# Optimization experiments

Measured on AMD Instinct MI355X. Metric: run time of the kernel, lower is better.

## Reference

```python
"""Two layers of a hybrid causal decoder trunk.

Each layer: macaron half-step SwiGLU FFN -> parallel token-mixing sub-layer
(sliding-window GQA with attention sinks | LongNet-style dilated attention
groups | cross-attention into memory tokens), merged by per-channel sigmoid
gates and one output projection -> second macaron half-step SwiGLU FFN.
Every sub-layer is wrapped in sandwich RMSNorm (pre and post); the post-norm
output is added to the residual (the FFNs with weight 1/2).
A single T5 relative-position bias table (32 causal log buckets, per head) is
shared by all layers and added to both self-attention mixers.

Inputs:  x (BATCH, SEQ, D_MODEL) float32, mem (BATCH, MEM_LEN, D_MODEL) float32
Output:  (BATCH, SEQ, D_MODEL)
"""
import math
import jax, jax.numpy as jnp
from jax import lax
import numpy as np

D_MODEL = 1024
BATCH = 4
SEQ = 8192
DEPTH = 2

HEAD_DIM = 64
SWA_HEADS = 6
SWA_KV_HEADS = 2
SWA_GROUP = SWA_HEADS // SWA_KV_HEADS
SWA_WINDOW = 128
DIL_WINDOWS = (128, 512, 2048)
DIL_RATES = (1, 4, 16)
DIL_GROUPS = 3
DIL_HEADS_PER_GROUP = 2
DIL_HEADS = DIL_GROUPS * DIL_HEADS_PER_GROUP
MEM_HEADS = 4
MEM_LEN = 256
N_BUCKETS = 32
MAX_DISTANCE = 2048
SELF_HEADS = SWA_HEADS + DIL_HEADS
FFN_DIM = 2816
BLOCK = 128
N_BRANCH = 3
N_SANDWICH = 6
EPS = 1e-6

A_Q = SWA_HEADS * HEAD_DIM
A_KV = SWA_KV_HEADS * HEAD_DIM
B_W = DIL_HEADS * HEAD_DIM
C_W = MEM_HEADS * HEAD_DIM
P_IN = A_Q + 2 * A_KV + 3 * B_W + C_W


def rms_norm(x, gain):
    x32 = x.astype(jnp.float32)
    y = x32 * lax.rsqrt(jnp.mean(x32 * x32, axis=-1, keepdims=True) + EPS)
    return (y * gain.astype(jnp.float32)).astype(x.dtype)


def swiglu(x, w_in, w_out):
    a, b = jnp.split(x @ w_in, 2, axis=-1)
    return (jax.nn.silu(a) * b) @ w_out


def t5_bucket(dist):
    """Causal T5 bucketing of non-negative distances into N_BUCKETS."""
    max_exact = N_BUCKETS // 2
    d = jnp.maximum(dist, 1).astype(jnp.float32)
    large = max_exact + (jnp.log(d / max_exact) / math.log(MAX_DISTANCE / max_exact)
                         * (N_BUCKETS - max_exact)).astype(jnp.int32)
    large = jnp.minimum(large, N_BUCKETS - 1)
    return jnp.where(dist < max_exact, dist, large)


def band_distance():
    """Query-row minus key-col distance inside a (BLOCK, 2*BLOCK) band, clipped >= 0."""
    row = jnp.arange(BLOCK)[:, None]
    col = jnp.arange(2 * BLOCK)[None, :]
    return jnp.maximum(row + BLOCK - col, 0)


def band_mask(n_blocks, max_dist):
    row = jnp.arange(BLOCK)[:, None]
    col = jnp.arange(2 * BLOCK)[None, :]
    dist = row + BLOCK - col
    key_pos = jnp.arange(n_blocks)[:, None, None] * BLOCK - BLOCK + col[None]
    return ((dist >= 0) & (dist <= max_dist))[None] & (key_pos >= 0)


def key_windows(t):
    """(N, L, H, hd) -> (N, nb, 2*BLOCK, H, hd): previous + current key block."""
    n, l = t.shape[:2]
    nb = l // BLOCK
    tp = jnp.pad(t, ((0, 0), (BLOCK, 0), (0, 0), (0, 0))).reshape(n, nb + 1, BLOCK, *t.shape[2:])
    return jnp.concatenate([tp[:, :-1], tp[:, 1:]], axis=2)


def banded_attention(q, k, v, bias, max_dist, sink):
    """Causal banded attention over distances 0..max_dist (max_dist <= BLOCK).
    q: (N, L, Hk, G, hd); k, v: (N, L, Hk, hd); bias: (Hk, G, BLOCK, 2*BLOCK);
    sink: (Hk, G) per-head sink logit or None.
    Returns out (N, L, Hk, G, hd) and log-denominator (N, L, Hk, G)."""
    n, l, hk, g, hd = q.shape
    nb = l // BLOCK
    qb = q.reshape(n, nb, BLOCK, hk, g, hd)
    kw = key_windows(k)
    vw = key_windows(v)
    s = jnp.einsum('nbqhgd,nbkhd->nbhgqk', qb, kw,
                   preferred_element_type=jnp.float32) * (hd ** -0.5) + bias
    mask = band_mask(nb, max_dist)[None, :, None, None]
    s = jnp.where(mask, s, -jnp.inf)
    m = jnp.max(s, axis=-1)
    if sink is not None:
        sink32 = sink.astype(jnp.float32)[None, None, :, :, None]
        m = jnp.maximum(m, sink32)
    p = jnp.exp(s - m[..., None])
    denom = jnp.sum(p, axis=-1)
    if sink is not None:
        denom = denom + jnp.exp(sink32 - m)
    o = jnp.einsum('nbhgqk,nbkhd->nbqhgd', p, vw.astype(jnp.float32))
    o = o / jnp.moveaxis(denom, -1, 2)[..., None]
    lse = jnp.moveaxis(m + jnp.log(denom), -1, 2)
    return o.reshape(n, l, hk, g, hd), lse.reshape(n, l, hk, g)


def dilated_group(q, k, v, rate, window, bias):
    """Causal dilated attention: keys at distances 0, r, 2r, ..., window.
    Keys are gathered by stride (residue classes mod r), then banded attention
    runs over each strided subsequence. q, k, v: (B, S, H, hd)."""
    b, s, h, hd = q.shape
    l = s // rate
    lp = -(-l // BLOCK) * BLOCK

    def to_sub(t):
        t = t.reshape(b, l, rate, h, hd).transpose(0, 2, 1, 3, 4).reshape(b * rate, l, h, hd)
        return jnp.pad(t, ((0, 0), (0, lp - l), (0, 0), (0, 0)))

    o, lse = banded_attention(to_sub(q)[:, :, :, None], to_sub(k), to_sub(v),
                              bias, window // rate, None)
    o = o[:, :l, :, 0].reshape(b, rate, l, h, hd).transpose(0, 2, 1, 3, 4).reshape(b, s, h, hd)
    lse = lse[:, :l, :, 0].reshape(b, rate, l, h).transpose(0, 2, 1, 3).reshape(b, s, h)
    return o, lse


def mixing_sublayer(h, mem, bias_a, bias_b, mem_gain, w_in, sinks, w_mem_kv,
                    w_gate, b_gate, w_br_a, w_br_b, w_br_c, w_o):
    b, s, _ = h.shape
    z = h @ w_in
    qa, ka, va, qb, kb, vb, qc = jnp.split(
        z, np.cumsum([A_Q, A_KV, A_KV, B_W, B_W, B_W])[:].tolist(), axis=-1)

    oa, _ = banded_attention(
        qa.reshape(b, s, SWA_KV_HEADS, SWA_GROUP, HEAD_DIM),
        ka.reshape(b, s, SWA_KV_HEADS, HEAD_DIM),
        va.reshape(b, s, SWA_KV_HEADS, HEAD_DIM),
        bias_a, SWA_WINDOW - 1, sinks.reshape(SWA_KV_HEADS, SWA_GROUP))
    oa = oa.reshape(b, s, A_Q).astype(h.dtype)

    qb = qb.reshape(b, s, DIL_GROUPS, DIL_HEADS_PER_GROUP, HEAD_DIM)
    kb = kb.reshape(b, s, DIL_GROUPS, DIL_HEADS_PER_GROUP, HEAD_DIM)
    vb = vb.reshape(b, s, DIL_GROUPS, DIL_HEADS_PER_GROUP, HEAD_DIM)
    outs, lses = [], []
    for gi in range(DIL_GROUPS):
        o_g, l_g = dilated_group(qb[:, :, gi], kb[:, :, gi], vb[:, :, gi],
                                 DIL_RATES[gi], DIL_WINDOWS[gi], bias_b[gi])
        outs.append(o_g)
        lses.append(l_g)
    o_stack = jnp.stack(outs, axis=2)
    alpha = jax.nn.softmax(jnp.stack(lses, axis=2), axis=2)
    ob = (o_stack * alpha[..., None]).reshape(b, s, B_W).astype(h.dtype)

    mh = rms_norm(mem, mem_gain)
    kc, vc = jnp.split(mh @ w_mem_kv, 2, axis=-1)
    kc = kc.reshape(b, MEM_LEN, MEM_HEADS, HEAD_DIM)
    vc = vc.reshape(b, MEM_LEN, MEM_HEADS, HEAD_DIM)
    qc = qc.reshape(b, s, MEM_HEADS, HEAD_DIM)
    sc = jnp.einsum('bshd,bmhd->bhsm', qc, kc,
                    preferred_element_type=jnp.float32) * (HEAD_DIM ** -0.5)
    pc = jax.nn.softmax(sc, axis=-1)
    oc = jnp.einsum('bhsm,bmhd->bshd', pc, vc.astype(jnp.float32))
    oc = oc.reshape(b, s, C_W).astype(h.dtype)

    gates = jax.nn.sigmoid(h @ w_gate + b_gate.reshape(-1)).reshape(b, s, N_BRANCH, D_MODEL)
    merged = (gates[:, :, 0] * (oa @ w_br_a)
              + gates[:, :, 1] * (ob @ w_br_b)
              + gates[:, :, 2] * (oc @ w_br_c))
    return merged @ w_o


def setup_inputs(seed: int = 0) -> dict:
    key = jax.random.key(seed)
    ks = jax.random.split(key, 20)
    f32 = jnp.float32

    def nrm(k, shape, fan_in):
        return jax.random.normal(k, shape, f32) * (fan_in ** -0.5)

    return {
        "x": jax.random.normal(ks[0], (BATCH, SEQ, D_MODEL), f32),
        "mem": jax.random.normal(ks[1], (BATCH, MEM_LEN, D_MODEL), f32),
        "rel_bias": 0.5 * jax.random.normal(ks[2], (N_BUCKETS, SELF_HEADS), f32),
        "norm_gain": 1.0 + 0.05 * jax.random.normal(ks[3], (DEPTH, N_SANDWICH, D_MODEL), f32),
        "mem_norm_gain": 1.0 + 0.05 * jax.random.normal(ks[4], (DEPTH, D_MODEL), f32),
        "w_ffn1_in": nrm(ks[5], (DEPTH, D_MODEL, 2 * FFN_DIM), D_MODEL),
        "w_ffn1_out": nrm(ks[6], (DEPTH, FFN_DIM, D_MODEL), FFN_DIM),
        "w_in": nrm(ks[7], (DEPTH, D_MODEL, P_IN), D_MODEL),
        "sinks": 0.5 * jax.random.normal(ks[8], (DEPTH, SWA_HEADS), f32),
        "w_mem_kv": nrm(ks[9], (DEPTH, D_MODEL, 2 * C_W), D_MODEL),
        "w_gate": nrm(ks[10], (DEPTH, D_MODEL, N_BRANCH * D_MODEL), D_MODEL),
        "b_gate": 0.01 * jax.random.normal(ks[11], (DEPTH, N_BRANCH, D_MODEL), f32),
        "w_br_a": nrm(ks[12], (DEPTH, A_Q, D_MODEL), A_Q),
        "w_br_b": nrm(ks[13], (DEPTH, B_W, D_MODEL), B_W),
        "w_br_c": nrm(ks[14], (DEPTH, C_W, D_MODEL), C_W),
        "w_o": nrm(ks[15], (DEPTH, D_MODEL, D_MODEL), D_MODEL),
        "w_ffn2_in": nrm(ks[16], (DEPTH, D_MODEL, 2 * FFN_DIM), D_MODEL),
        "w_ffn2_out": nrm(ks[17], (DEPTH, FFN_DIM, D_MODEL), FFN_DIM),
    }


def reference(x, mem, rel_bias, norm_gain, mem_norm_gain, w_ffn1_in, w_ffn1_out,
              w_in, sinks, w_mem_kv, w_gate, b_gate, w_br_a, w_br_b, w_br_c, w_o,
              w_ffn2_in, w_ffn2_out):
    table = rel_bias.astype(jnp.float32)
    dist = band_distance()
    bias_a = table[t5_bucket(dist)][..., :SWA_HEADS].transpose(2, 0, 1)
    bias_a = bias_a.reshape(SWA_KV_HEADS, SWA_GROUP, BLOCK, 2 * BLOCK)
    bias_b = []
    for gi in range(DIL_GROUPS):
        h0 = SWA_HEADS + gi * DIL_HEADS_PER_GROUP
        bg = table[t5_bucket(dist * DIL_RATES[gi])][..., h0:h0 + DIL_HEADS_PER_GROUP]
        bias_b.append(bg.transpose(2, 0, 1)[:, None])

    for l in range(DEPTH):
        g = norm_gain[l]
        x = x + 0.5 * rms_norm(swiglu(rms_norm(x, g[0]), w_ffn1_in[l], w_ffn1_out[l]), g[1])
        y = mixing_sublayer(rms_norm(x, g[2]), mem, bias_a, bias_b, mem_norm_gain[l],
                            w_in[l], sinks[l], w_mem_kv[l], w_gate[l], b_gate[l],
                            w_br_a[l], w_br_b[l], w_br_c[l], w_o[l])
        x = x + rms_norm(y, g[3])
        x = x + 0.5 * rms_norm(swiglu(rms_norm(x, g[4]), w_ffn2_in[l], w_ffn2_out[l]), g[5])
    return x
```

## Files before the change

kernel.hip:

```cpp
#include <hip/hip_runtime.h>
#include <hip/hip_cooperative_groups.h>
#include <cstdio>
#include <cstdint>
namespace cg = cooperative_groups;

#ifndef ONE_LAUNCH
#define ONE_LAUNCH 1
#endif

#define LAS __attribute__((address_space(3)))
#define GAS __attribute__((address_space(1)))

namespace pg8 {
#define PG8_LAS __attribute__((address_space(3)))
typedef unsigned short bf16_t;
typedef short bf16x8 __attribute__((ext_vector_type(8)));
typedef float f32x4 __attribute__((ext_vector_type(4)));
typedef unsigned u32x4 __attribute__((ext_vector_type(4)));
constexpr int BM = 256, BK = 64, HALF = 128, HTB = HALF * BK * 2  , STAGE_BYTES = 8 * HTB, NXCD = 8, WGM = 8;

__host__ __device__ __forceinline__ int lds_byte(int r, int c) { const int st = (r >> 4) * 2 + (c >> 5), rr = r & 15, cc = c & 31, ob = rr * 64 + cc * 2; return st * 1024 + (ob ^ (((ob >> 9) & 1) << 5)); }
__host__ __device__ __forceinline__ void stage_rc(int b, int& R, int& C) { const int st = b / 1024, sb = b % 1024, swz = sb ^ (((sb >> 9) & 1) << 5); R = (st >> 1) * 16 + swz / 64; C = (st & 1) * 32 + (swz % 64) / 2; }
__host__ __device__ __forceinline__ int perm32(int rho) { const int n = rho >> 4, i = rho & 15; return 8 * (i >> 2) + 4 * n + (i & 3); }

struct Unit { int pm, pn; };
struct Gemm { const bf16_t* A; const bf16_t* Bt; int M, N, K, lda; };

struct StaticOrder {
    int nM, nN, nwg, G, c;
    __host__ __device__ void init(int M, int N, int G_, int c_) { nM = M / BM; nN = N / BM; nwg = nM * nN; G = G_; c = c_; }
    __host__ __device__ bool next(int i, Unit& u) const {
        const long L = (long)i * G + c; if (L >= nwg) return false;
        int wgid = (int)L; { const int q = nwg / NXCD, r = nwg % NXCD, xcd = wgid % NXCD, off = wgid / NXCD; wgid = (xcd < r ? xcd * (q + 1) : r * (q + 1) + (xcd - r) * q) + off; }
        const int nig = WGM * nN, gid = wgid / nig, fm = gid * WGM, gsz = (nM - fm) < WGM ? (nM - fm) : WGM;
        u.pm = fm + ((wgid % nig) % gsz); u.pn = (wgid % nig) / gsz; return true;
    }
    __device__ __forceinline__ void a_ready(const Unit&) const {}
    __device__ __forceinline__ void done(const Unit&) const {}
};

typedef float f32x2_t __attribute__((ext_vector_type(2)));
typedef __bf16 bf16x2_t __attribute__((ext_vector_type(2)));
__device__ __forceinline__ unsigned cvt_pk_bf16(float lo, float hi) { f32x2_t v = {lo, hi}; bf16x2_t b = __builtin_convertvector(v, bf16x2_t); return __builtin_bit_cast(unsigned, b); }
__device__ __forceinline__ float bf_lo(unsigned w) { return __uint_as_float(w << 16); }
__device__ __forceinline__ float bf_hi(unsigned w) { return __uint_as_float(w & 0xffff0000u); }
__device__ __forceinline__ float sigmoid_f(float v) { return __builtin_amdgcn_rcpf(1.0f + __builtin_amdgcn_exp2f(-1.4426950408889634f * v)); }

template <int MODE> struct Epi {
    static constexpr bool PERM = true, AFTER_DRAIN = false;
    bf16_t* O; int ldc; const float* bias; const bf16_t* G; int ldg; int accum;
    __device__ __forceinline__ void operator()(const f32x4 (&acc)[2][2][4][2], const Unit& u, int wr, int wc, int fr, int fq) const {
        const int row0 = u.pm * BM + wr * 64 + fr;
        if constexpr (MODE == 1) {
            const int col0 = u.pn * HALF + wc * 32 + 8 * fq;
#pragma unroll
            for (int ai = 0; ai < 2; ++ai)
#pragma unroll
                for (int m = 0; m < 4; ++m) {
                    bf16_t* rowp = O + (size_t)(row0 + ai * HALF + m * 16) * ldc + col0;
                    float h[8];
#pragma unroll
                    for (int n = 0; n < 2; ++n)
#pragma unroll
                        for (int e = 0; e < 4; ++e) { const float a = acc[ai][0][m][n][e], b = acc[ai][1][m][n][e]; h[n * 4 + e] = a * sigmoid_f(a) * b; }
                    u32x4 w; w.x = cvt_pk_bf16(h[0], h[1]); w.y = cvt_pk_bf16(h[2], h[3]); w.z = cvt_pk_bf16(h[4], h[5]); w.w = cvt_pk_bf16(h[6], h[7]);
                    *(u32x4*)rowp = w;
                }
        } else {
            const int col0 = u.pn * BM + wc * 32 + 8 * fq;
#pragma unroll
            for (int bj = 0; bj < 2; ++bj) {
                const int c = col0 + bj * HALF;
                f32x4 bv0 = (f32x4){0.f, 0.f, 0.f, 0.f}, bv1 = bv0;
                if constexpr (MODE == 2) { bv0 = *(const f32x4*)(bias + c); bv1 = *(const f32x4*)(bias + c + 4); }
#pragma unroll
                for (int ai = 0; ai < 2; ++ai)
#pragma unroll
                    for (int m = 0; m < 4; ++m) {
                        const size_t row = (size_t)(row0 + ai * HALF + m * 16);
                        f32x4 v0 = acc[ai][bj][m][0], v1 = acc[ai][bj][m][1];
                        if constexpr (MODE == 2) {
                            v0 = v0 + bv0; v1 = v1 + bv1;
#pragma unroll
                            for (int e = 0; e < 4; ++e) { v0[e] = sigmoid_f(v0[e]); v1[e] = sigmoid_f(v1[e]); }
                        }
                        if constexpr (MODE == 3) {
                            const u32x4 g = *(const u32x4*)(G + row * ldg + c);
                            v0[0] *= bf_lo(g.x); v0[1] *= bf_hi(g.x); v0[2] *= bf_lo(g.y); v0[3] *= bf_hi(g.y);
                            v1[0] *= bf_lo(g.z); v1[1] *= bf_hi(g.z); v1[2] *= bf_lo(g.w); v1[3] *= bf_hi(g.w);
                            if (accum) {
                                const u32x4 pv = *(const u32x4*)(O + row * ldc + c);
                                v0[0] += bf_lo(pv.x); v0[1] += bf_hi(pv.x); v0[2] += bf_lo(pv.y); v0[3] += bf_hi(pv.y);
                                v1[0] += bf_lo(pv.z); v1[1] += bf_hi(pv.z); v1[2] += bf_lo(pv.w); v1[3] += bf_hi(pv.w);
                            }
                        }
                        u32x4 w; w.x = cvt_pk_bf16(v0[0], v0[1]); w.y = cvt_pk_bf16(v0[2], v0[3]); w.z = cvt_pk_bf16(v1[0], v1[1]); w.w = cvt_pk_bf16(v1[2], v1[3]);
                        *(u32x4*)(O + row * ldc + c) = w;
                    }
            }
        }
    }
};

template <class Epi, class Sched, bool ALIGN_EPI = true>
__device__ __forceinline__ void gemm_phase(PG8_LAS unsigned char* lds, const Gemm g, const Sched& S, const Epi& E, const int tid) {
    const int wid = __builtin_amdgcn_readfirstlane(tid >> 6), lane = tid & 63, wr = wid >> 2, wc = wid & 3, fr = lane & 15, fq = lane >> 4;
    const int K = g.K, nt = K / BK, lda = g.lda;
    unsigned voffA[2], voffB[2];
#pragma unroll
    for (int i = 0; i < 2; ++i) { int R, C; stage_rc(tid * 16 + i * 8192, R, C); const int Rb = Epi::PERM ? ((R & ~31) + perm32(R & 31)) : R;
        voffA[i] = (unsigned)(R * lda + C) * 2u; voffB[i] = (unsigned)(Rb * K + C) * 2u; }
    const size_t kstep = (size_t)(BK * 2);
    const size_t hstepA = (size_t)HALF * lda * 2, hstepB = (size_t)HALF * K * 2;
    const size_t tstepA = 2 * hstepA, tstepB = 2 * hstepB;
    const unsigned ldsw = (unsigned)wid * 1024u;
    const int aoff = lds_byte(wr * 64 + fr, fq * 8), boff = lds_byte(wc * 32 + fr, fq * 8);
#define PG8_SA(b, h) (((b) * 2 + (h)) * HTB)
#define PG8_SB(b, h) ((4 + (b) * 2 + (h)) * HTB)
#define PG8_STAGE(bufoff, gbase, voff) do { _Pragma("unroll") for (int _i = 0; _i < 2; ++_i) \
        __builtin_amdgcn_global_load_lds((const unsigned*)((const char*)(gbase) + (voff)[_i]), (PG8_LAS unsigned*)(lds + (bufoff) + ldsw + _i * 8192), 16, 0, 0); } while (0)
#define PG8_LDA(dst, b, h) do { _Pragma("unroll") for (int m = 0; m < 4; ++m) _Pragma("unroll") for (int k = 0; k < 2; ++k) dst[m][k] = *(const PG8_LAS bf16x8*)(lds + PG8_SA(b, h) + aoff + m * 2048 + k * 1024); } while (0)
#define PG8_LDB(dst, b, h) do { _Pragma("unroll") for (int n = 0; n < 2; ++n) _Pragma("unroll") for (int k = 0; k < 2; ++k) dst[n][k] = *(const PG8_LAS bf16x8*)(lds + PG8_SB(b, h) + boff + n * 2048 + k * 1024); } while (0)
#define PG8_MMA(ai, bj, At, Bt) do { __builtin_amdgcn_s_setprio(1); _Pragma("unroll") for (int m = 0; m < 4; ++m) _Pragma("unroll") for (int n = 0; n < 2; ++n) _Pragma("unroll") for (int k = 0; k < 2; ++k) \
        acc[ai][bj][m][n] = __builtin_amdgcn_mfma_f32_16x16x32_bf16(Bt[n][k], At[m][k], acc[ai][bj][m][n], 0, 0, 0); __builtin_amdgcn_s_setprio(0); } while (0)
#define PG8_WAIT_V(n) asm volatile("s_waitcnt vmcnt(" #n ")" ::: "memory")
#define PG8_WAIT_L(n) asm volatile("s_waitcnt lgkmcnt(" #n ")" ::: "memory")
#define PG8_BAR __builtin_amdgcn_s_barrier()
#define PG8_SCHED __builtin_amdgcn_sched_barrier(0)
    Unit cur, nxt; int ui = 0;
    if (!S.next(0, cur)) return;
    f32x4 acc[2][2][4][2];
#pragma unroll
    for (int a = 0; a < 2; ++a)
#pragma unroll
        for (int b = 0; b < 2; ++b)
#pragma unroll
            for (int m = 0; m < 4; ++m)
#pragma unroll
                for (int n = 0; n < 2; ++n) acc[a][b][m][n] = (f32x4){0.f, 0.f, 0.f, 0.f};
    bf16x8 At[4][2], B0[2][2], B1[2][2];
    const char* cA = (const char*)g.A + (size_t)cur.pm * tstepA; const char* cB = (const char*)g.Bt + (size_t)cur.pn * tstepB;
    S.a_ready(cur);
    PG8_STAGE(PG8_SB(0, 0), cB, voffB); PG8_STAGE(PG8_SB(0, 1), cB + hstepB, voffB); PG8_STAGE(PG8_SA(0, 0), cA, voffA); PG8_STAGE(PG8_SA(0, 1), cA + hstepA, voffA);
    if (wr == 1) PG8_BAR;
    PG8_WAIT_V(2); PG8_BAR;
    PG8_STAGE(PG8_SB(1, 0), cB + kstep, voffB); PG8_STAGE(PG8_SA(1, 0), cA + kstep, voffA); PG8_STAGE(PG8_SB(1, 1), cB + hstepB + kstep, voffB);
    PG8_WAIT_V(6); PG8_BAR;
    for (;;) {
        const bool has_next = S.next(ui + 1, nxt);
        const char* nA = has_next ? (const char*)g.A + (size_t)nxt.pm * tstepA : cA; const char* nB = has_next ? (const char*)g.Bt + (size_t)nxt.pn * tstepB : cB;
        for (int t = 0; t < nt; t += 2) {
            const bool last = (t == nt - 2);
            const char* a1 = cA + (size_t)(t + 1) * kstep;
            const char* a2 = last ? nA : cA + (size_t)(t + 2) * kstep; const char* b2 = last ? nB : cB + (size_t)(t + 2) * kstep;
            const char* a3 = a2 + kstep; const char* b3 = b2 + kstep;
            if (last && has_next) S.a_ready(nxt);
            PG8_LDB(B0, 0, 0); PG8_LDB(B1, 0, 1); PG8_SCHED; PG8_LDA(At, 0, 0); PG8_STAGE(PG8_SA(1, 1), a1 + hstepA, voffA);
            PG8_WAIT_V(8); PG8_WAIT_L(0); PG8_BAR; PG8_MMA(0, 0, At, B0); PG8_MMA(0, 1, At, B1); PG8_BAR; PG8_SCHED;
            PG8_LDA(At, 0, 1); PG8_STAGE(PG8_SB(0, 0), b2, voffB); PG8_STAGE(PG8_SB(0, 1), b2 + hstepB, voffB); PG8_STAGE(PG8_SA(0, 0), a2, voffA);
            PG8_WAIT_V(8); PG8_WAIT_L(0); PG8_BAR; PG8_MMA(1, 0, At, B0); PG8_MMA(1, 1, At, B1); PG8_BAR; PG8_SCHED;
            PG8_LDB(B0, 1, 0); PG8_LDB(B1, 1, 1); PG8_SCHED; PG8_LDA(At, 1, 0); PG8_STAGE(PG8_SA(0, 1), a2 + hstepA, voffA);
            PG8_WAIT_V(8); PG8_WAIT_L(0); PG8_BAR; PG8_MMA(0, 0, At, B0); PG8_MMA(0, 1, At, B1); PG8_BAR; PG8_SCHED;
            PG8_LDA(At, 1, 1); PG8_STAGE(PG8_SB(1, 0), b3, voffB); PG8_STAGE(PG8_SB(1, 1), b3 + hstepB, voffB); PG8_STAGE(PG8_SA(1, 0), a3, voffA);
            PG8_WAIT_V(8); PG8_WAIT_L(0); PG8_BAR; PG8_MMA(1, 0, At, B0); PG8_MMA(1, 1, At, B1); PG8_BAR; PG8_SCHED;
        }
        if constexpr (ALIGN_EPI) { if (wr == 0) PG8_BAR; }
        E(acc, cur, wr, wc, fr, fq); S.done(cur);
        if (!has_next) break;
#pragma unroll
        for (int a = 0; a < 2; ++a)
#pragma unroll
            for (int b = 0; b < 2; ++b)
#pragma unroll
                for (int m = 0; m < 4; ++m)
#pragma unroll
                    for (int n = 0; n < 2; ++n) acc[a][b][m][n] = (f32x4){0.f, 0.f, 0.f, 0.f};
        cur = nxt; cA = nA; cB = nB; ++ui;
        if constexpr (ALIGN_EPI) { if (wr == 1) PG8_BAR; }
    }
    PG8_WAIT_V(0);
    if constexpr (!ALIGN_EPI) { if (wr == 0) PG8_BAR; }
    PG8_BAR;
#undef PG8_SA
#undef PG8_SB
#undef PG8_STAGE
#undef PG8_LDA
#undef PG8_LDB
#undef PG8_MMA
#undef PG8_WAIT_V
#undef PG8_WAIT_L
#undef PG8_BAR
#undef PG8_SCHED
}
}

typedef unsigned short bf16;
typedef short bf16x8 __attribute__((ext_vector_type(8)));
typedef float f32x4 __attribute__((ext_vector_type(4)));
typedef float f32x16 __attribute__((ext_vector_type(16)));
typedef unsigned v4u __attribute__((ext_vector_type(4)));
typedef unsigned v2u __attribute__((ext_vector_type(2)));

constexpr int DM = 1024, NBATCH = 4, SEQ = 8192, MTOK = NBATCH * SEQ, FFN = 2816, PIN = 2048, NGATE = 3072, MEMLEN = 256, MEMROWS = NBATCH * MEMLEN;
constexpr int NWAVES = 8;
constexpr float EPSN = 1e-6f;
constexpr float LOG2E = 1.4426950408889634f, LN2 = 0.6931471805599453f;
constexpr float C2 = 0.125f * LOG2E;

constexpr size_t MiB = (size_t)1 << 20;
constexpr size_t WS_WB = 1 * MiB, WS_KVMEM = 49 * MiB, WS_MH = 50 * MiB, WS_LSE = 52 * MiB, WS_XN = 54 * MiB, WS_R = 118 * MiB;
constexpr size_t WS_H = WS_R, WS_YF = WS_R + 176 * MiB;
constexpr size_t WS_Z = WS_R, WS_GATES = WS_R + 128 * MiB, WS_OALL = WS_R + 320 * MiB, WS_MERGED = WS_R, WS_YM = WS_R + 64 * MiB;
constexpr size_t WS_END = WS_R + 384 * MiB;
constexpr size_t WO_F1IN = 0, WO_F1OUT = 5767168, WO_WIN = 8650752, WO_WGATE = 10747904, WO_BRA = 13893632, WO_BRB = 14286848, WO_BRC = 14680064,
                 WO_WO = 14942208, WO_F2IN = 15990784, WO_F2OUT = 21757952, WO_MEMKV = 24641536;
constexpr int RING_BYTES = 131072, LUT_OFF = RING_BYTES, LUT_PITCH = 132, LDS_BYTES = 147456;

struct Params { const float* in[18]; float* out; unsigned char* ws; int ph_lo, ph_hi, coop, pad; };

#define LDS_WAIT() asm volatile("s_waitcnt lgkmcnt(0)" ::: "memory")
__device__ __forceinline__ unsigned pk2(float lo, float hi) { return pg8::cvt_pk_bf16(lo, hi); }
__device__ __forceinline__ float wave_sum(float v) {
#pragma unroll
    for (int o = 1; o < 64; o <<= 1) v += __shfl_xor(v, o);
    return v;
}

__device__ __forceinline__ void transpose_item(const float* W, int K, int N, bf16* WT, int k0, int n0, int rowbase, LAS float* scr, int lane) {
#pragma unroll 8
    for (int i = 0; i < 32; ++i) { const int kk = 2 * i + (lane >> 5); scr[kk * 33 + (lane & 31)] = W[(size_t)(k0 + kk) * N + n0 + (lane & 31)]; }
    LDS_WAIT(); asm volatile("" ::: "memory");
    const int c = lane & 7;
#pragma unroll
    for (int j = 0; j < 4; ++j) { const int n = (lane >> 3) + 8 * j; const LAS float* s = scr + (8 * c) * 33 + n;
        v4u o; o.x = pk2(s[0 * 33], s[1 * 33]); o.y = pk2(s[2 * 33], s[3 * 33]); o.z = pk2(s[4 * 33], s[5 * 33]); o.w = pk2(s[6 * 33], s[7 * 33]);
        *(v4u*)(WT + (size_t)(rowbase + n) * K + k0 + 8 * c) = o; }
    LDS_WAIT(); asm volatile("" ::: "memory");
}
__device__ __forceinline__ void tr_plain(const float* W, int K, int N, bf16* WT, int r, LAS float* scr, int lane) {
    const int nblk = N / 32, kb = r / nblk, nb = r % nblk;
    transpose_item(W, K, N, WT, 64 * kb, 32 * nb, 32 * nb, scr, lane);
}
__device__ __forceinline__ void tr_ffnin(const float* W, bf16* WT, int r, LAS float* scr, int lane) {
    const int nblk = (2 * FFN) / 32, kb = r / nblk, nb = r % nblk, n0 = 32 * nb;
    const int isb = n0 >= FFN ? 1 : 0, j = n0 - isb * FFN;
    const int rowbase = (j >> 7) * 256 + isb * 128 + (j & 127);
    transpose_item(W, DM, 2 * FFN, WT, 64 * kb, n0, rowbase, scr, lane);
}

__device__ __forceinline__ void convert_weights(const Params& p, int l, bf16* WB, LAS unsigned char* lds, int gw, int ngw, int wave, int lane) {
    LAS float* scr = (LAS float*)(lds + wave * 16384);
    constexpr int I_FIN = 16 * 176, I_FOUT = 44 * 32, I_WIN = 16 * 64, I_WG = 16 * 96, I_BRA = 6 * 32, I_BRC = 4 * 32, I_WO = 16 * 32, I_MKV = 16 * 16;
    constexpr int NITEMS = 2 * I_FIN + 2 * I_FOUT + I_WIN + I_WG + 2 * I_BRA + I_BRC + I_WO + I_MKV;
    const float* f1in = p.in[5] + (size_t)l * DM * 2 * FFN; const float* f1out = p.in[6] + (size_t)l * FFN * DM;
    const float* win = p.in[7] + (size_t)l * DM * PIN; const float* wmkv = p.in[9] + (size_t)l * DM * 512;
    const float* wgate = p.in[10] + (size_t)l * DM * NGATE;
    const float* bra = p.in[12] + (size_t)l * 384 * DM; const float* brb = p.in[13] + (size_t)l * 384 * DM; const float* brc = p.in[14] + (size_t)l * 256 * DM;
    const float* wo = p.in[15] + (size_t)l * DM * DM; const float* f2in = p.in[16] + (size_t)l * DM * 2 * FFN; const float* f2out = p.in[17] + (size_t)l * FFN * DM;
    for (int it = gw; it < NITEMS; it += ngw) {
        int r = it;
        if (r < I_FIN) { tr_ffnin(f1in, WB + WO_F1IN, r, scr, lane); continue; } r -= I_FIN;
        if (r < I_FIN) { tr_ffnin(f2in, WB + WO_F2IN, r, scr, lane); continue; } r -= I_FIN;
        if (r < I_FOUT) { tr_plain(f1out, FFN, DM, WB + WO_F1OUT, r, scr, lane); continue; } r -= I_FOUT;
        if (r < I_FOUT) { tr_plain(f2out, FFN, DM, WB + WO_F2OUT, r, scr, lane); continue; } r -= I_FOUT;
        if (r < I_WIN) { tr_plain(win, DM, PIN, WB + WO_WIN, r, scr, lane); continue; } r -= I_WIN;
        if (r < I_WG) { tr_plain(wgate, DM, NGATE, WB + WO_WGATE, r, scr, lane); continue; } r -= I_WG;
        if (r < I_BRA) { tr_plain(bra, 384, DM, WB + WO_BRA, r, scr, lane); continue; } r -= I_BRA;
        if (r < I_BRA) { tr_plain(brb, 384, DM, WB + WO_BRB, r, scr, lane); continue; } r -= I_BRA;
        if (r < I_BRC) { tr_plain(brc, 256, DM, WB + WO_BRC, r, scr, lane); continue; } r -= I_BRC;
        if (r < I_WO) { tr_plain(wo, DM, DM, WB + WO_WO, r, scr, lane); continue; } r -= I_WO;
        tr_plain(wmkv, DM, 512, WB + WO_MEMKV, r, scr, lane);
    }
}

__device__ __forceinline__ void row_pass(const float* xin, const bf16* y, const float* gpost, float scale, float* xout, const float* gpre, bf16* xn, int lane) {
    const f32x4* xr = (const f32x4*)xin + lane;
    f32x4 v[4];
#pragma unroll
    for (int j = 0; j < 4; ++j) v[j] = xr[64 * j];
    if (y) {
        const v2u* yr = (const v2u*)y + lane;
        f32x4 yv[4]; float ss = 0.f;
#pragma unroll
        for (int j = 0; j < 4; ++j) { const v2u w = yr[64 * j]; yv[j] = (f32x4){pg8::bf_lo(w.x), pg8::bf_hi(w.x), pg8::bf_lo(w.y), pg8::bf_hi(w.y)};
            ss += (yv[j].x * yv[j].x + yv[j].y * yv[j].y) + (yv[j].z * yv[j].z + yv[j].w * yv[j].w); }
        const float rs = scale / sqrtf(wave_sum(ss) * (1.f / DM) + EPSN);
#pragma unroll
        for (int j = 0; j < 4; ++j) { const f32x4 g = ((const f32x4*)gpost)[lane + 64 * j]; v[j] = v[j] + yv[j] * g * rs; }
    }
    if (xout) {
        f32x4* xo = (f32x4*)xout + lane;
#pragma unroll
        for (int j = 0; j < 4; ++j) xo[64 * j] = v[j];
    }
    if (xn) {
        float s2 = 0.f;
#pragma unroll
        for (int j = 0; j < 4; ++j) s2 += (v[j].x * v[j].x + v[j].y * v[j].y) + (v[j].z * v[j].z + v[j].w * v[j].w);
        const float rstd = 1.f / sqrtf(wave_sum(s2) * (1.f / DM) + EPSN);
        v2u* o8 = (v2u*)xn + lane;
#pragma unroll
        for (int j = 0; j < 4; ++j) { const f32x4 g = ((const f32x4*)gpre)[lane + 64 * j]; const f32x4 t = v[j] * g * rstd;
            v2u w; w.x = pk2(t.x, t.y); w.y = pk2(t.z, t.w); o8[64 * j] = w; }
    }
}

__device__ __forceinline__ int crow(int r, int hi) { return (r & 3) + 8 * (r >> 2) + 4 * hi; }
#define MFMA32(a, b, c) __builtin_amdgcn_mfma_f32_32x32x16_bf16((a), (b), (c), 0, 0, 0)

template <bool MASKED>
__device__ __forceinline__ void attn_wave(const bf16* qp, long qstep, const bf16* kp, long kstep, const bf16* vp, long vstep, bf16* op, long ostep,
                                          float* lsep, long lsestep, int i0, int t_lo, int t_hi, int maxd, const LAS float* lut, float m0, float l0, int lane) {
    const int q = lane & 31, hi = lane >> 5, qi = i0 + q;
    bf16x8 qf[4];
    { const bf16* qrow = qp + (long)qi * qstep + 8 * hi;
#pragma unroll
      for (int d0 = 0; d0 < 4; ++d0) qf[d0] = *(const bf16x8*)(qrow + 16 * d0); }
    float m = m0, l = (hi == 0) ? l0 : 0.f;
    f32x16 o0, o1;
#pragma unroll
    for (int r = 0; r < 16; ++r) { o0[r] = 0.f; o1[r] = 0.f; }
    for (int t = t_lo; t <= t_hi; ++t) {
        const int kv0 = 32 * t;
        bf16x8 kf[4];
        { const bf16* krow = kp + (long)(kv0 + q) * kstep + 8 * hi;
#pragma unroll
          for (int d0 = 0; d0 < 4; ++d0) kf[d0] = *(const bf16x8*)(krow + 16 * d0); }
        f32x16 p;
#pragma unroll
        for (int r = 0; r < 16; ++r) p[r] = 0.f;
#pragma unroll
        for (int d0 = 0; d0 < 4; ++d0) p = MFMA32(kf[d0], qf[d0], p);
        float tmax = -INFINITY;
#pragma unroll
        for (int r = 0; r < 16; ++r) {
            float s = p[r] * C2;
            if (MASKED) {
                const int dist = qi - (kv0 + crow(r, hi));
                const bool ok = (dist >= 0) && (dist <= maxd);
                const int di = dist < 0 ? 0 : (dist > 128 ? 128 : dist);
                s += lut[di];
                s = ok ? s : -INFINITY;
            }
            p[r] = s; tmax = fmaxf(tmax, s);
        }
        tmax = fmaxf(tmax, __shfl_xor(tmax, 32));
        const float mn = fmaxf(m, tmax);
        const float sc = __builtin_amdgcn_exp2f(m - mn);
        m = mn; l *= sc;
#pragma unroll
        for (int r = 0; r < 16; ++r) { o0[r] *= sc; o1[r] *= sc; }
        float ps = 0.f;
#pragma unroll
        for (int r = 0; r < 16; ++r) { const float e = __builtin_amdgcn_exp2f(p[r] - mn); p[r] = e; ps += e; }
        l += ps;
        v4u pw0, pw1;
        pw0.x = pk2(p[0], p[1]); pw0.y = pk2(p[2], p[3]); pw0.z = pk2(p[4], p[5]); pw0.w = pk2(p[6], p[7]);
        pw1.x = pk2(p[8], p[9]); pw1.y = pk2(p[10], p[11]); pw1.z = pk2(p[12], p[13]); pw1.w = pk2(p[14], p[15]);
        const bf16x8 pb0 = __builtin_bit_cast(bf16x8, pw0), pb1 = __builtin_bit_cast(bf16x8, pw1);
#pragma unroll
        for (int s = 0; s < 2; ++s) {
#pragma unroll
            for (int db = 0; db < 2; ++db) {
                bf16x8 va;
#pragma unroll
                for (int j = 0; j < 8; ++j) { const int kk = kv0 + 16 * s + 8 * (j >> 2) + 4 * hi + (j & 3); va[j] = (short)vp[(long)kk * vstep + 32 * db + q]; }
                if (db == 0) o0 = MFMA32(va, s == 0 ? pb0 : pb1, o0); else o1 = MFMA32(va, s == 0 ? pb0 : pb1, o1);
            }
        }
    }
    l += __shfl_xor(l, 32);
    const float inv = 1.f / l;
    bf16* orow = op + (long)qi * ostep + 4 * hi;
#pragma unroll
    for (int g = 0; g < 4; ++g) {
        v2u w0, w1;
        w0.x = pk2(o0[4 * g] * inv, o0[4 * g + 1] * inv); w0.y = pk2(o0[4 * g + 2] * inv, o0[4 * g + 3] * inv);
        w1.x = pk2(o1[4 * g] * inv, o1[4 * g + 1] * inv); w1.y = pk2(o1[4 * g + 2] * inv, o1[4 * g + 3] * inv);
        *(v2u*)(orow + 8 * g) = w0; *(v2u*)(orow + 32 + 8 * g) = w1;
    }
    if (lsep && hi == 0) lsep[(long)qi * lsestep] = m * LN2 + logf(l);
}

struct Job { int mode; const bf16* A; int lda; const bf16* Bt; int M, N, K; bf16* O; int ldc; const float* bias; const bf16* G; int ldg; int accum; };

__device__ __forceinline__ void run_job(const Job& J, LAS unsigned char* lds, int G, int bid, int tid) {
    pg8::Gemm g{J.A, J.Bt, J.M, J.N, J.K, J.lda};
    pg8::StaticOrder S; S.init(J.M, J.N, G, bid);
    if (J.mode == 0) { pg8::Epi<0> E{J.O, J.ldc, J.bias, J.G, J.ldg, J.accum}; pg8::gemm_phase<pg8::Epi<0>, pg8::StaticOrder, true>(lds, g, S, E, tid); }
    else if (J.mode == 1) { pg8::Epi<1> E{J.O, J.ldc, J.bias, J.G, J.ldg, J.accum}; pg8::gemm_phase<pg8::Epi<1>, pg8::StaticOrder, true>(lds, g, S, E, tid); }
    else if (J.mode == 2) { pg8::Epi<2> E{J.O, J.ldc, J.bias, J.G, J.ldg, J.accum}; pg8::gemm_phase<pg8::Epi<2>, pg8::StaticOrder, true>(lds, g, S, E, tid); }
    else { pg8::Epi<3> E{J.O, J.ldc, J.bias, J.G, J.ldg, J.accum}; pg8::gemm_phase<pg8::Epi<3>, pg8::StaticOrder, true>(lds, g, S, E, tid); }
}

__global__ void __launch_bounds__(NWAVES * 64, 2) mega_fwd(Params p) {
    extern __shared__ __attribute__((aligned(16))) unsigned char lds_raw[];
    LAS unsigned char* lds = (LAS unsigned char*)lds_raw;
    const int G = gridDim.x, bid = blockIdx.x;
    LAS float* lut = (LAS float*)(lds + LUT_OFF);
    const float* rel_bias = p.in[2];
    const int tid = threadIdx.x;

    for (int i = tid; i < 12 * 129; i += NWAVES * 64) {
        const int h = i / 129, dist = i % 129;
        const int rate = h < 8 ? 1 : (h < 10 ? 4 : 16);
        const int d = dist * rate;
        int bucket;
        if (d < 16) bucket = d;
        else { const float fd = (float)d; int large = 16 + (int)(logf(fd / 16.0f) / 4.852030263919617f * 16.0f); bucket = large < 31 ? large : 31; }
        lut[h * LUT_PITCH + dist] = rel_bias[bucket * 12 + h] * LOG2E;
    }
    __syncthreads();

    cg::grid_group grid = cg::this_grid();
    for (int ph = p.ph_lo; ph < p.ph_hi; ++ph) {
        int tidv = threadIdx.x; asm volatile("" : "+v"(tidv));
        const int lane = tidv & 63, wave = __builtin_amdgcn_readfirstlane(tidv >> 6);
        const int gw = bid * NWAVES + wave, ngw = G * NWAVES;
        unsigned char* ws = p.ws; asm volatile("" : "+s"(ws));
        float* out = p.out; asm volatile("" : "+s"(out));
        bf16* WB = (bf16*)(ws + WS_WB); bf16* KVMEM = (bf16*)(ws + WS_KVMEM); bf16* MH = (bf16*)(ws + WS_MH); float* LSE = (float*)(ws + WS_LSE);
        bf16* XN = (bf16*)(ws + WS_XN); bf16* H = (bf16*)(ws + WS_H); bf16* YF = (bf16*)(ws + WS_YF); bf16* Z = (bf16*)(ws + WS_Z);
        bf16* GATES = (bf16*)(ws + WS_GATES); bf16* OALL = (bf16*)(ws + WS_OALL); bf16* MERGED = (bf16*)(ws + WS_MERGED); bf16* YM = (bf16*)(ws + WS_YM);
        const float* x_in = p.in[0]; const float* mem = p.in[1]; const float* norm_gain = p.in[3]; const float* mem_gain = p.in[4];
        const float* sinks = p.in[8]; const float* b_gate = p.in[11];
        if (ph == 0) {
            convert_weights(p, 0, WB, lds, gw, ngw, wave, lane);
            for (int m = gw; m < MEMROWS; m += ngw) row_pass(mem + (size_t)m * DM, nullptr, nullptr, 0.f, nullptr, mem_gain, MH + (size_t)m * DM, lane);
            for (int m = gw; m < MTOK; m += ngw) row_pass(x_in + (size_t)m * DM, nullptr, nullptr, 0.f, nullptr, norm_gain, XN + (size_t)m * DM, lane);
        } else {
            const int l = (ph - 1) / 12, lp = (ph - 1) % 12;
            const float* gn = norm_gain + (size_t)l * 6 * DM;
            if (lp == 0 || lp == 1 || lp == 2 || lp == 3 || lp == 6 || lp == 7 || lp == 9 || lp == 10) {
                const int njobs = (lp == 3) ? 2 : (lp == 6 ? 3 : 1);
                for (int j = 0; j < njobs; ++j) {
                    Job J; J.bias = nullptr; J.G = nullptr; J.ldg = 0; J.accum = 0; J.M = MTOK;
                    if (lp == 0 || lp == 9) { J.mode = 1; J.A = XN; J.lda = DM; J.K = DM; J.Bt = WB + (lp == 0 ? WO_F1IN : WO_F2IN); J.N = 2 * FFN; J.O = H; J.ldc = FFN; }
                    else if (lp == 1 || lp == 10) { J.mode = 0; J.A = H; J.lda = FFN; J.K = FFN; J.Bt = WB + (lp == 1 ? WO_F1OUT : WO_F2OUT); J.N = DM; J.O = YF; J.ldc = DM; }
                    else if (lp == 2) { J.mode = 0; J.A = MH; J.lda = DM; J.K = DM; J.Bt = WB + WO_MEMKV; J.M = MEMROWS; J.N = 512; J.O = KVMEM; J.ldc = 512; }
                    else if (lp == 3) {
                        if (j == 0) { J.mode = 0; J.A = XN; J.lda = DM; J.K = DM; J.Bt = WB + WO_WIN; J.N = PIN; J.O = Z; J.ldc = PIN; }
                        else { J.mode = 2; J.A = XN; J.lda = DM; J.K = DM; J.Bt = WB + WO_WGATE; J.N = NGATE; J.O = GATES; J.ldc = NGATE; J.bias = b_gate + (size_t)l * NGATE; }
                    }
                    else if (lp == 6) {
                        J.mode = 3; J.lda = DM; J.N = DM; J.O = MERGED; J.ldc = DM; J.ldg = NGATE; J.accum = j > 0 ? 1 : 0;
                        if (j == 0) { J.A = OALL; J.K = 384; J.Bt = WB + WO_BRA; J.G = GATES; }
                        else if (j == 1) { J.A = OALL + 384; J.K = 384; J.Bt = WB + WO_BRB; J.G = GATES + DM; }
                        else { J.A = OALL + 768; J.K = 256; J.Bt = WB + WO_BRC; J.G = GATES + 2 * DM; }
                    }
                    else { J.mode = 0; J.A = MERGED; J.lda = DM; J.K = DM; J.Bt = WB + WO_WO; J.N = DM; J.O = YM; J.ldc = DM; }
                    run_job(J, lds, G, bid, tidv);
                }
            }
            if (lp == 2) {
                const float* xin = (l == 0) ? x_in : out;
                for (int m = gw; m < MTOK; m += ngw) row_pass(xin + (size_t)m * DM, YF + (size_t)m * DM, gn + 1 * DM, 0.5f, out + (size_t)m * DM, gn + 2 * DM, XN + (size_t)m * DM, lane);
            } else if (lp == 4) {
                for (int tk = gw; tk < 6144; tk += ngw) {
                    const int sl = tk & 255, b = (tk >> 8) & 3, hd = tk >> 10;
                    const int gi = hd >> 1, sh = 2 * gi;
                    const int spr = 256 >> sh;
                    const int rho = sl / spr, i0 = 32 * (sl % spr);
                    const long row0 = (long)b * SEQ + rho, st = 1L << sh;
                    const int t_hi = i0 >> 5, t_lo = t_hi >= 4 ? t_hi - 4 : 0;
                    attn_wave<true>(Z + row0 * PIN + 640 + hd * 64, st * PIN, Z + row0 * PIN + 1024 + hd * 64, st * PIN, Z + row0 * PIN + 1408 + hd * 64, st * PIN,
                                    OALL + row0 * DM + 384 + hd * 64, st * DM, LSE + row0 * 6 + hd, st * 6, i0, t_lo, t_hi, 128, lut + (6 + hd) * LUT_PITCH, -1e30f, 0.f, lane);
                }
            } else if (lp == 5) {
                for (int tk = gw; tk < 6144; tk += ngw) {
                    const int sl = tk & 255, bh = tk >> 8, b = bh / 6, h = bh % 6, kvh = h / 3;
                    const int i0 = 32 * sl; const long row0 = (long)b * SEQ;
                    const int t_hi = sl, t_lo = t_hi >= 4 ? t_hi - 4 : 0;
                    attn_wave<true>(Z + row0 * PIN + h * 64, PIN, Z + row0 * PIN + 384 + kvh * 64, PIN, Z + row0 * PIN + 512 + kvh * 64, PIN,
                                    OALL + row0 * DM + h * 64, DM, nullptr, 0, i0, t_lo, t_hi, 127, lut + h * LUT_PITCH, sinks[l * 6 + h] * LOG2E, 1.f, lane);
                }
                for (int tk = gw; tk < 4096; tk += ngw) {
                    const int sl = tk & 255, bh = tk >> 8, b = bh >> 2, h = bh & 3;
                    const long row0 = (long)b * SEQ;
                    attn_wave<false>(Z + row0 * PIN + 1792 + h * 64, PIN, KVMEM + (long)b * MEMLEN * 512 + h * 64, 512, KVMEM + (long)b * MEMLEN * 512 + 256 + h * 64, 512,
                                     OALL + row0 * DM + 768 + h * 64, DM, nullptr, 0, 32 * sl, 0, 7, 0, lut, -1e30f, 0.f, lane);
                }
                for (int idx = bid * (NWAVES * 64) + tidv; idx < MTOK * 48; idx += G * NWAVES * 64) {
                    const int t = idx / 48, c = idx % 48, head = c >> 3, hg = head & 1;
                    const float* ls = LSE + (size_t)t * 6;
                    const float a0 = ls[hg], a1 = ls[2 + hg], a2 = ls[4 + hg], mine = ls[head];
                    const float mx = fmaxf(a0, fmaxf(a1, a2));
                    const float den = __expf(a0 - mx) + __expf(a1 - mx) + __expf(a2 - mx);
                    const float alpha = __expf(mine - mx) / den;
                    v4u* pp = (v4u*)(OALL + (size_t)t * DM + 384 + c * 8);
                    const v4u w = *pp; v4u o;
                    o.x = pk2(pg8::bf_lo(w.x) * alpha, pg8::bf_hi(w.x) * alpha); o.y = pk2(pg8::bf_lo(w.y) * alpha, pg8::bf_hi(w.y) * alpha);
                    o.z = pk2(pg8::bf_lo(w.z) * alpha, pg8::bf_hi(w.z) * alpha); o.w = pk2(pg8::bf_lo(w.w) * alpha, pg8::bf_hi(w.w) * alpha);
                    *pp = o;
                }
            } else if (lp == 8) {
                for (int m = gw; m < MTOK; m += ngw) row_pass(out + (size_t)m * DM, YM + (size_t)m * DM, gn + 3 * DM, 1.0f, out + (size_t)m * DM, gn + 4 * DM, XN + (size_t)m * DM, lane);
            } else if (lp == 11) {
                const bool more = (l == 0);
                for (int m = gw; m < MTOK; m += ngw) row_pass(out + (size_t)m * DM, YF + (size_t)m * DM, gn + 5 * DM, 0.5f, out + (size_t)m * DM,
                                                                more ? norm_gain + 6 * DM : nullptr, more ? XN + (size_t)m * DM : nullptr, lane);
                if (more) {
                    convert_weights(p, 1, WB, lds, gw, ngw, wave, lane);
                    for (int m = gw; m < MEMROWS; m += ngw) row_pass(mem + (size_t)m * DM, nullptr, nullptr, 0.f, nullptr, mem_gain + DM, MH + (size_t)m * DM, lane);
                }
            }
        }
        if (p.coop && ph + 1 < p.ph_hi) grid.sync();
        else __syncthreads();
    }
}

constexpr int N_PHASES = 25;
extern "C" void kernel_launch(void* const* d_in, const int* in_sizes, int n_in, void* d_out, int out_size, void* d_ws, size_t ws_size, hipStream_t stream) {
    static int grid = 0;
    if (grid == 0) {
        if (n_in != 18 || in_sizes[0] != MTOK * DM || out_size != MTOK * DM || ws_size < WS_END) {
            fprintf(stderr, "kernel_launch: unexpected shapes (n_in %d, in0 %d, out %d, ws %zu < %zu); nothing launched\n", n_in, n_in > 0 ? in_sizes[0] : -1, out_size, ws_size, (size_t)WS_END);
            grid = -1; return; }
        int dev = 0, cus = 0, per_cu = 0;
        if (hipGetDevice(&dev) != hipSuccess || hipDeviceGetAttribute(&cus, hipDeviceAttributeMultiprocessorCount, dev) != hipSuccess) { grid = -1; return; }
        if (hipFuncSetAttribute((const void*)mega_fwd, hipFuncAttributeMaxDynamicSharedMemorySize, LDS_BYTES) != hipSuccess) { fprintf(stderr, "kernel_launch: hipFuncSetAttribute failed\n"); grid = -1; return; }
        if (hipOccupancyMaxActiveBlocksPerMultiprocessor(&per_cu, (const void*)mega_fwd, NWAVES * 64, LDS_BYTES) != hipSuccess || per_cu < 1) { fprintf(stderr, "kernel_launch: occupancy query reports %d\n", per_cu); per_cu = 1; }
        (void)hipGetLastError();
        grid = cus;
        if (grid != 256) fprintf(stderr, "kernel_launch: note: %d CUs\n", grid);
    }
    if (grid < 0) return;
    Params p{};
    for (int i = 0; i < 18; ++i) p.in[i] = (const float*)d_in[i];
    p.out = (float*)d_out; p.ws = (unsigned char*)d_ws;
#if ONE_LAUNCH
    p.ph_lo = 0; p.ph_hi = N_PHASES; p.coop = 1; p.pad = 0;
    void* args[] = {&p};
    hipError_t e = hipLaunchCooperativeKernel((const void*)mega_fwd, dim3(grid), dim3(NWAVES * 64), args, LDS_BYTES, stream);
    if (e != hipSuccess) fprintf(stderr, "cooperative launch failed: %s (grid %d)\n", hipGetErrorString(e), grid);
#else
    for (int ph = 0; ph < N_PHASES; ++ph) {
        p.ph_lo = ph; p.ph_hi = ph + 1; p.coop = 0; p.pad = 0;
        hipLaunchKernelGGL(mega_fwd, dim3(grid), dim3(NWAVES * 64), LDS_BYTES, stream, p);
    }
#endif
}
```

Baseline: 4.680 ms.

## Replace grid.sync with hierarchical per-XCD atomic barrier and compact dilated attention output

Replaces the cooperative-groups grid barrier between phases (after the first) with a two-level barrier. Blocks first count up on a per-XCD counter, then one leader per XCD arrives at a top-level counter, with spin timeouts. The control words live in workspace and are zeroed by a memset before each launch. Separately, the dilated-attention output now goes to a compact 384-wide scratch buffer (OBT, aliased on XN), and the merge step reads from it, which shrinks the strided writes. REP_* repetition macros are added for profiling but default to 1. The custom barrier brings memory-ordering risk and an extra memset launch in exchange for a cheaper global sync.

```diff
diff --git a/kernel.hip b/kernel.hip
--- a/kernel.hip
+++ b/kernel.hip
@@ -6,6 +6,16 @@
 
 #ifndef ONE_LAUNCH
 #define ONE_LAUNCH 1
+#endif
+
+#ifndef REP_GEMM
+#define REP_GEMM 1
+#endif
+#ifndef REP_ATTN
+#define REP_ATTN 1
+#endif
+#ifndef REP_ROW
+#define REP_ROW 1
 #endif
 
 #define LAS __attribute__((address_space(3)))
@@ -214,7 +224,8 @@
 constexpr size_t WS_END = WS_R + 384 * MiB;
 constexpr size_t WO_F1IN = 0, WO_F1OUT = 5767168, WO_WIN = 8650752, WO_WGATE = 10747904, WO_BRA = 13893632, WO_BRB = 14286848, WO_BRC = 14680064,
                  WO_WO = 14942208, WO_F2IN = 15990784, WO_F2OUT = 21757952, WO_MEMKV = 24641536;
-constexpr int RING_BYTES = 131072, LUT_OFF = RING_BYTES, LUT_PITCH = 132, LDS_BYTES = 147456;
+constexpr int RING_BYTES = 131072, LUT_OFF = RING_BYTES, LUT_PITCH = 132, MISC_OFF = 139264, LDS_BYTES = 147456;
+constexpr size_t WS_CTL = 0, CTL_ZERO_BYTES = 65536;
 
 struct Params { const float* in[18]; float* out; unsigned char* ws; int ph_lo, ph_hi, coop, pad; };
 
@@ -382,6 +393,74 @@
     if (lsep && hi == 0) lsep[(long)qi * lsestep] = m * LN2 + logf(l);
 }
 
+#define XB_TMO      128
+#define XB_XCNT(j)  (256  + 64 * (j))
+#define XB_XSUB(j)  (1280 + 64 * (j))
+#define XB_XGEN(j)  (2304 + 64 * (j))
+#define XB_TOP      3328
+#define XB_TOPGEN   3392
+#define XCD_BAR_WORDS 3456
+#define XB_SPIN_CAP (1u << 18)
+
+__device__ __forceinline__ unsigned xb_ld(unsigned* p)              { return __hip_atomic_load(p, __ATOMIC_RELAXED, __HIP_MEMORY_SCOPE_AGENT); }
+__device__ __forceinline__ unsigned xb_add(unsigned* p, unsigned v) { return __hip_atomic_fetch_add(p, v, __ATOMIC_RELAXED, __HIP_MEMORY_SCOPE_AGENT); }
+__device__ __forceinline__ unsigned xb_xcc_id() { return (unsigned)__builtin_amdgcn_s_getreg((3 << 11) | 20) & 0xFu; }
+#define XB_SPIN(cond, bar) do { unsigned _sp = 0; while (cond) { __builtin_amdgcn_s_sleep(1); \
+    if ((++_sp & 255u) == 0u) { if (xb_ld(&(bar)[XB_TMO])) break; if (_sp > XB_SPIN_CAP) { atomicAdd(&(bar)[XB_TMO], 1u); break; } } } } while (0)
+
+struct XcdBarrier {
+    unsigned* bar; unsigned x;
+    volatile LAS unsigned* st;
+};
+
+__device__ __forceinline__ XcdBarrier xcd_barrier_post(unsigned* bar, volatile LAS unsigned* st) {
+    XcdBarrier b; b.bar = bar; b.x = xb_xcc_id(); b.st = st;
+    if (threadIdx.x == 0) (void)xb_add(&bar[XB_XCNT(b.x)], 1u);
+    return b;
+}
+__device__ __forceinline__ void xcd_barrier_complete(unsigned* bar, unsigned x, unsigned& nloc, unsigned& nx) {
+    const unsigned G = gridDim.x * gridDim.y * gridDim.z;
+    unsigned sum, cnt, mine, sp = 0u;
+    for (;;) {
+        sum = 0u; cnt = 0u; mine = 0u;
+#pragma unroll
+        for (unsigned j = 0; j < 16; ++j) { const unsigned c = xb_ld(&bar[XB_XCNT(j)]); sum += c; cnt += (c > 0u) ? 1u : 0u; mine = (j == x) ? c : mine; }
+        if (sum == G) break;
+        __builtin_amdgcn_s_sleep(1);
+        if ((++sp & 255u) == 0u) { if (xb_ld(&bar[XB_TMO])) break; if (sp > XB_SPIN_CAP) { atomicAdd(&bar[XB_TMO], 1u); break; } }
+    }
+    nloc = mine > 0u ? mine : 1u; nx = cnt > 0u ? cnt : 1u;
+}
+
+__device__ __forceinline__ void xcd_barrier(const XcdBarrier& b) {
+    asm volatile("s_waitcnt vmcnt(0)" ::: "memory");
+    __syncthreads();
+    if (threadIdx.x == 0) {
+        unsigned* bar = b.bar;
+        __builtin_amdgcn_s_waitcnt(0);
+        unsigned nloc = b.st[0], nx = b.st[1];
+        if (nloc == 0u) { xcd_barrier_complete(bar, b.x, nloc, nx); b.st[0] = nloc; b.st[1] = nx; }
+        const unsigned old = xb_add(&bar[XB_XSUB(b.x)], 1u);
+        const unsigned gen = old / nloc;
+        if (old + 1u == (gen + 1u) * nloc) {
+            __builtin_amdgcn_fence(__ATOMIC_RELEASE, "agent");
+            asm volatile("s_waitcnt vmcnt(0)" ::: "memory");
+            const unsigned og = xb_add(&bar[XB_TOP], 1u);
+            const unsigned tg = og / nx;
+            if (og + 1u == (tg + 1u) * nx) xb_add(&bar[XB_TOPGEN], 1u);
+            else XB_SPIN(xb_ld(&bar[XB_TOPGEN]) == tg, bar);
+            __builtin_amdgcn_fence(__ATOMIC_ACQUIRE, "agent");
+            xb_add(&bar[XB_XGEN(b.x)], 1u);
+            asm volatile("s_waitcnt vmcnt(0)" ::: "memory");
+        } else {
+            XB_SPIN(xb_ld(&bar[XB_XGEN(b.x)]) == gen, bar);
+            __builtin_amdgcn_fence(__ATOMIC_ACQUIRE, "agent");
+            asm volatile("s_waitcnt vmcnt(0)" ::: "memory");
+        }
+    }
+    __syncthreads();
+}
+
 struct Job { int mode; const bf16* A; int lda; const bf16* Bt; int M, N, K; bf16* O; int ldc; const float* bias; const bf16* G; int ldg; int accum; };
 
 __device__ __forceinline__ void run_job(const Job& J, LAS unsigned char* lds, int G, int bid, int tid) {
@@ -410,9 +489,12 @@
         else { const float fd = (float)d; int large = 16 + (int)(logf(fd / 16.0f) / 4.852030263919617f * 16.0f); bucket = large < 31 ? large : 31; }
         lut[h * LUT_PITCH + dist] = rel_bias[bucket * 12 + h] * LOG2E;
     }
+    if (tid < 32) ((LAS unsigned*)(lds + MISC_OFF))[tid] = 0u;
     __syncthreads();
 
     cg::grid_group grid = cg::this_grid();
+    XcdBarrier bar; bar.bar = (unsigned*)(p.ws + WS_CTL); bar.x = 0; bar.st = nullptr;
+    if (p.coop) bar = xcd_barrier_post((unsigned*)(p.ws + WS_CTL), (volatile LAS unsigned*)(lds + MISC_OFF) + 8);
     for (int ph = p.ph_lo; ph < p.ph_hi; ++ph) {
         int tidv = threadIdx.x; asm volatile("" : "+v"(tidv));
         const int lane = tidv & 63, wave = __builtin_amdgcn_readfirstlane(tidv >> 6);
@@ -421,6 +503,7 @@
         float* out = p.out; asm volatile("" : "+s"(out));
         bf16* WB = (bf16*)(ws + WS_WB); bf16* KVMEM = (bf16*)(ws + WS_KVMEM); bf16* MH = (bf16*)(ws + WS_MH); float* LSE = (float*)(ws + WS_LSE);
         bf16* XN = (bf16*)(ws + WS_XN); bf16* H = (bf16*)(ws + WS_H); bf16* YF = (bf16*)(ws + WS_YF); bf16* Z = (bf16*)(ws + WS_Z);
+        bf16* OBT = (bf16*)(ws + WS_XN);
         bf16* GATES = (bf16*)(ws + WS_GATES); bf16* OALL = (bf16*)(ws + WS_OALL); bf16* MERGED = (bf16*)(ws + WS_MERGED); bf16* YM = (bf16*)(ws + WS_YM);
         const float* x_in = p.in[0]; const float* mem = p.in[1]; const float* norm_gain = p.in[3]; const float* mem_gain = p.in[4];
         const float* sinks = p.in[8]; const float* b_gate = p.in[11];
@@ -433,6 +516,7 @@
             const float* gn = norm_gain + (size_t)l * 6 * DM;
             if (lp == 0 || lp == 1 || lp == 2 || lp == 3 || lp == 6 || lp == 7 || lp == 9 || lp == 10) {
                 const int njobs = (lp == 3) ? 2 : (lp == 6 ? 3 : 1);
+                for (int rep = 0; rep < REP_GEMM; ++rep)
                 for (int j = 0; j < njobs; ++j) {
                     Job J; J.bias = nullptr; J.G = nullptr; J.ldg = 0; J.accum = 0; J.M = MTOK;
                     if (lp == 0 || lp == 9) { J.mode = 1; J.A = XN; J.lda = DM; J.K = DM; J.Bt = WB + (lp == 0 ? WO_F1IN : WO_F2IN); J.N = 2 * FFN; J.O = H; J.ldc = FFN; }
@@ -454,8 +538,10 @@
             }
             if (lp == 2) {
                 const float* xin = (l == 0) ? x_in : out;
-                for (int m = gw; m < MTOK; m += ngw) row_pass(xin + (size_t)m * DM, YF + (size_t)m * DM, gn + 1 * DM, 0.5f, out + (size_t)m * DM, gn + 2 * DM, XN + (size_t)m * DM, lane);
+                for (int rep = 0; rep < REP_ROW; ++rep)
+                for (int m = gw; m < MTOK; m += ngw) row_pass(xin + (size_t)m * DM, YF + (size_t)m * DM, gn + 1 * DM, rep == REP_ROW - 1 ? 0.5f : 0.f, out + (size_t)m * DM, gn + 2 * DM, XN + (size_t)m * DM, lane);
             } else if (lp == 4) {
+                for (int rep = 0; rep < REP_ATTN; ++rep)
                 for (int tk = gw; tk < 6144; tk += ngw) {
                     const int sl = tk & 255, b = (tk >> 8) & 3, hd = tk >> 10;
                     const int gi = hd >> 1, sh = 2 * gi;
@@ -464,9 +550,10 @@
                     const long row0 = (long)b * SEQ + rho, st = 1L << sh;
                     const int t_hi = i0 >> 5, t_lo = t_hi >= 4 ? t_hi - 4 : 0;
                     attn_wave<true>(Z + row0 * PIN + 640 + hd * 64, st * PIN, Z + row0 * PIN + 1024 + hd * 64, st * PIN, Z + row0 * PIN + 1408 + hd * 64, st * PIN,
-                                    OALL + row0 * DM + 384 + hd * 64, st * DM, LSE + row0 * 6 + hd, st * 6, i0, t_lo, t_hi, 128, lut + (6 + hd) * LUT_PITCH, -1e30f, 0.f, lane);
+                                    OBT + row0 * 384 + hd * 64, st * 384, LSE + row0 * 6 + hd, st * 6, i0, t_lo, t_hi, 128, lut + (6 + hd) * LUT_PITCH, -1e30f, 0.f, lane);
                 }
             } else if (lp == 5) {
+                for (int rep = 0; rep < REP_ATTN; ++rep) {
                 for (int tk = gw; tk < 6144; tk += ngw) {
                     const int sl = tk & 255, bh = tk >> 8, b = bh / 6, h = bh % 6, kvh = h / 3;
                     const int i0 = 32 * sl; const long row0 = (long)b * SEQ;
@@ -488,16 +575,19 @@
                     const float den = __expf(a0 - mx) + __expf(a1 - mx) + __expf(a2 - mx);
                     const float alpha = __expf(mine - mx) / den;
                     v4u* pp = (v4u*)(OALL + (size_t)t * DM + 384 + c * 8);
-                    const v4u w = *pp; v4u o;
+                    const v4u w = *(const v4u*)(OBT + (size_t)t * 384 + c * 8); v4u o;
                     o.x = pk2(pg8::bf_lo(w.x) * alpha, pg8::bf_hi(w.x) * alpha); o.y = pk2(pg8::bf_lo(w.y) * alpha, pg8::bf_hi(w.y) * alpha);
                     o.z = pk2(pg8::bf_lo(w.z) * alpha, pg8::bf_hi(w.z) * alpha); o.w = pk2(pg8::bf_lo(w.w) * alpha, pg8::bf_hi(w.w) * alpha);
                     *pp = o;
                 }
+                }
             } else if (lp == 8) {
-                for (int m = gw; m < MTOK; m += ngw) row_pass(out + (size_t)m * DM, YM + (size_t)m * DM, gn + 3 * DM, 1.0f, out + (size_t)m * DM, gn + 4 * DM, XN + (size_t)m * DM, lane);
+                for (int rep = 0; rep < REP_ROW; ++rep)
+                for (int m = gw; m < MTOK; m += ngw) row_pass(out + (size_t)m * DM, YM + (size_t)m * DM, gn + 3 * DM, rep == REP_ROW - 1 ? 1.0f : 0.f, out + (size_t)m * DM, gn + 4 * DM, XN + (size_t)m * DM, lane);
             } else if (lp == 11) {
                 const bool more = (l == 0);
-                for (int m = gw; m < MTOK; m += ngw) row_pass(out + (size_t)m * DM, YF + (size_t)m * DM, gn + 5 * DM, 0.5f, out + (size_t)m * DM,
+                for (int rep = 0; rep < REP_ROW; ++rep)
+                for (int m = gw; m < MTOK; m += ngw) row_pass(out + (size_t)m * DM, YF + (size_t)m * DM, gn + 5 * DM, rep == REP_ROW - 1 ? 0.5f : 0.f, out + (size_t)m * DM,
                                                                 more ? norm_gain + 6 * DM : nullptr, more ? XN + (size_t)m * DM : nullptr, lane);
                 if (more) {
                     convert_weights(p, 1, WB, lds, gw, ngw, wave, lane);
@@ -505,8 +595,10 @@
                 }
             }
         }
-        if (p.coop && ph + 1 < p.ph_hi) grid.sync();
-        else __syncthreads();
+        if (p.coop && ph + 1 < p.ph_hi) {
+            if (ph == p.ph_lo) grid.sync();
+            else xcd_barrier(bar);
+        } else __syncthreads();
     }
 }
 
@@ -530,6 +622,7 @@
     for (int i = 0; i < 18; ++i) p.in[i] = (const float*)d_in[i];
     p.out = (float*)d_out; p.ws = (unsigned char*)d_ws;
 #if ONE_LAUNCH
+    if (hipMemsetAsync((char*)d_ws + WS_CTL, 0, CTL_ZERO_BYTES, stream) != hipSuccess) { fprintf(stderr, "kernel_launch: memset failed\n"); return; }
     p.ph_lo = 0; p.ph_hi = N_PHASES; p.coop = 1; p.pad = 0;
     void* args[] = {&p};
     hipError_t e = hipLaunchCooperativeKernel((const void*)mega_fwd, dim3(grid), dim3(NWAVES * 64), args, LDS_BYTES, stream);
```

Result: faster. 4.253 ms (-9.1%).
